# Performance work log

Measured on AMD Instinct MI355X. Metric: run time of the kernel, lower is better.

## Reference

```python
"""One inference step (1 layer) of a hybrid chunk-causal streaming encoder.

Layer (pre-RMSNorm, plain residual adds):
  x += 1/2 * SwiGLU_1(RMSNorm(x))                       (macaron half-step FFN)
  h  = RMSNorm(x); z = h @ W_in                         (ONE combined projection)
       z -> [conv GLU in (2*D_CONV) | q (16x64) | k (4x64) | v (4x64) | gates (2*D_MODEL)]
  branch A (Conformer conv): GLU -> causal depthwise conv (31) -> LayerNorm(channels) -> swish -> proj to D_MODEL
  branch B: sliding-window GQA with per-head attention sinks, partial rotary (first 16 of 64 dims,
            theta 500000), window of 128 frames rounded to 2 whole chunks before the own chunk
  x += (sigmoid(gA) * yA + sigmoid(gB) * yB) @ W_out     (gated merge + one output projection)
  x += 1/2 * SwiGLU_2(RMSNorm(x))
  x += sigmoid(RMSNorm(x) @ W_pg) * (p[i] @ W_pe)        (per-layer input embedding)
Final RMSNorm.

Inputs:  x_prompt (BATCH, SEQ, D_MODEL), x_sample (DEC_BATCH, DEC_SEQ, D_MODEL),
         p_prompt (DEPTH, BATCH, SEQ, 256), p_sample (DEPTH, DEC_BATCH, DEC_SEQ, 256),
         state_conv (DEPTH, DEC_BATCH, 30, D_CONV)            last 30 GLU outputs (conv input rows)
         cache_k, cache_v (DEPTH, DEC_BATCH, min(WINDOW, PAST_LEN), N_KV, HEAD_DIM)  rotated K / V rows
Returns (y_prompt, y_sample,
         new_k_prompt (DEPTH, BATCH, WINDOW, N_KV, HEAD_DIM), new_v_prompt (same),
         new_conv_prompt (DEPTH, BATCH, 30, D_CONV),
         new_k_sample (DEPTH, DEC_BATCH, min(WINDOW, PAST_LEN), N_KV, HEAD_DIM), new_v_sample (same),
         new_conv_sample (DEPTH, DEC_BATCH, 30, D_CONV))
"""
import jax, jax.numpy as jnp
from jax import lax

D_MODEL = 2048
BATCH = 2
SEQ = 4096
DEPTH = 1
DEC_BATCH = 8
DEC_SEQ = 64
PAST_LEN = 1024

CHUNK = 64
D_PLE = 256
D_FF = 5504
D_CONV = D_MODEL // 2
CONV_WIDTH = 31
HEAD_DIM = 64
N_HEADS = (D_MODEL // 2) // HEAD_DIM
N_KV = 4
GROUP = N_HEADS // N_KV
ROT_DIM = HEAD_DIM // 4
ROPE_THETA = 500000.0
WINDOW = 128
W_CHUNKS = WINDOW // CHUNK
EPS = 1e-6
Q_W = N_HEADS * HEAD_DIM
KV_W = N_KV * HEAD_DIM
IN_SPLITS = (D_CONV, 2 * D_CONV, 2 * D_CONV + Q_W, 2 * D_CONV + Q_W + KV_W,
             2 * D_CONV + Q_W + 2 * KV_W, 2 * D_CONV + Q_W + 2 * KV_W + D_MODEL)
IN_COLS = 2 * D_CONV + Q_W + 2 * KV_W + 2 * D_MODEL
NEG = -1e30


def rms_norm(x, g):
    xf = x.astype(jnp.float32)
    y = xf * lax.rsqrt(jnp.mean(xf * xf, -1, keepdims=True) + EPS)
    return (y * g.astype(jnp.float32)).astype(x.dtype)


def layer_norm(x, g, b):
    xf = x.astype(jnp.float32)
    mu = jnp.mean(xf, -1, keepdims=True)
    xc = xf - mu
    y = xc * lax.rsqrt(jnp.mean(xc * xc, -1, keepdims=True) + EPS)
    return (y * g.astype(jnp.float32) + b.astype(jnp.float32)).astype(x.dtype)


def swiglu(x, w_gu, w_down):
    g, u = jnp.split(x @ w_gu, 2, axis=-1)
    return (jax.nn.silu(g) * u) @ w_down


def rotary(x, pos):
    half = ROT_DIM // 2
    inv = ROPE_THETA ** (-jnp.arange(0, ROT_DIM, 2, dtype=jnp.float32) / ROT_DIM)
    ang = pos.astype(jnp.float32)[:, None] * inv[None, :]
    cos = jnp.cos(ang)[:, None, :]
    sin = jnp.sin(ang)[:, None, :]
    xr = x[..., :ROT_DIM].astype(jnp.float32)
    x1, x2 = xr[..., :half], xr[..., half:]
    rot = jnp.concatenate([x1 * cos - x2 * sin, x2 * cos + x1 * sin], -1)
    return jnp.concatenate([rot.astype(x.dtype), x[..., ROT_DIM:]], -1)


def depthwise_causal_conv(u_ext, w, b):
    y = lax.conv_general_dilated(u_ext, w[:, None, :], (1,), 'VALID',
                                 dimension_numbers=('NWC', 'WIO', 'NWC'),
                                 feature_group_count=u_ext.shape[-1])
    return y + b


def sink_attention(q, k, v, sinks, mask):
    s = jnp.einsum('...qhgd,...khd->...hgqk', q, k).astype(jnp.float32) * (HEAD_DIM ** -0.5)
    if mask is not None:
        s = jnp.where(mask, s, NEG)
    sink = jnp.broadcast_to(sinks.astype(jnp.float32)[..., None, None], s.shape[:-1] + (1,))
    p = jax.nn.softmax(jnp.concatenate([s, sink], -1), axis=-1)[..., :-1]
    return jnp.einsum('...hgqk,...khd->...qhgd', p.astype(v.dtype), v)


def window_attention_prompt(q, k, v, sinks):
    n, t = q.shape[:2]
    nc = t // CHUNK
    qb = q.reshape(n, nc, CHUNK, N_KV, GROUP, HEAD_DIM)
    pad = ((0, 0), (W_CHUNKS * CHUNK, 0), (0, 0), (0, 0))
    kp = jnp.pad(k, pad).reshape(n, nc + W_CHUNKS, CHUNK, N_KV, HEAD_DIM)
    vp = jnp.pad(v, pad).reshape(n, nc + W_CHUNKS, CHUNK, N_KV, HEAD_DIM)
    kb = jnp.concatenate([kp[:, j:j + nc] for j in range(W_CHUNKS + 1)], axis=2)
    vb = jnp.concatenate([vp[:, j:j + nc] for j in range(W_CHUNKS + 1)], axis=2)
    key_chunk = (jnp.arange(nc)[:, None]
                 + (jnp.arange((W_CHUNKS + 1) * CHUNK) // CHUNK)[None, :] - W_CHUNKS)
    mask = (key_chunk >= 0)[:, None, None, None, :]
    o = sink_attention(qb, kb, vb, sinks, mask)
    return o.reshape(n, t, Q_W)


def layer(x, pe, pos, conv_past, k_past, v_past,
          ffn1_norm, ffn1_w_gu, ffn1_w_down, mix_norm, w_in, conv_w, conv_b, conv_ln_g, conv_ln_b,
          conv_w_out, attn_sinks, attn_w_out, w_out, ffn2_norm, ffn2_w_gu, ffn2_w_down,
          ple_norm, ple_w_gate, ple_w_proj):
    n, t = x.shape[:2]
    x = x + 0.5 * swiglu(rms_norm(x, ffn1_norm), ffn1_w_gu, ffn1_w_down)
    h = rms_norm(x, mix_norm)
    a_lin, a_gate, q, k, v, g_conv, g_attn = jnp.split(h @ w_in, IN_SPLITS, axis=-1)
    u = a_lin * jax.nn.sigmoid(a_gate)
    u_ext = jnp.concatenate([conv_past, u], axis=1)
    y_conv = jax.nn.silu(layer_norm(depthwise_causal_conv(u_ext, conv_w, conv_b),
                                    conv_ln_g, conv_ln_b)) @ conv_w_out
    new_conv = u_ext[:, -(CONV_WIDTH - 1):]
    q = rotary(q.reshape(n, t, N_HEADS, HEAD_DIM), pos)
    k = rotary(k.reshape(n, t, N_KV, HEAD_DIM), pos)
    v = v.reshape(n, t, N_KV, HEAD_DIM)
    sinks = attn_sinks.reshape(N_KV, GROUP)
    if k_past is None:
        o = window_attention_prompt(q, k, v, sinks)
        new_k, new_v = k[:, -WINDOW:], v[:, -WINDOW:]
    else:
        kc = jnp.concatenate([k_past, k], axis=1)
        vc = jnp.concatenate([v_past, v], axis=1)
        o = sink_attention(q.reshape(n, t, N_KV, GROUP, HEAD_DIM), kc, vc, sinks, None)
        o = o.reshape(n, t, Q_W)
        w_rows = k_past.shape[1]
        new_k, new_v = kc[:, -w_rows:], vc[:, -w_rows:]
    y_attn = o @ attn_w_out
    x = x + (jax.nn.sigmoid(g_conv) * y_conv + jax.nn.sigmoid(g_attn) * y_attn) @ w_out
    x = x + 0.5 * swiglu(rms_norm(x, ffn2_norm), ffn2_w_gu, ffn2_w_down)
    x = x + jax.nn.sigmoid(rms_norm(x, ple_norm) @ ple_w_gate) * (pe @ ple_w_proj)
    return x, new_conv, new_k, new_v


def setup_inputs(seed: int = 0) -> dict:
    key = jax.random.key(seed)
    ks = iter(jax.random.split(key, 40))
    f32 = jnp.float32
    w_rows = min(WINDOW, PAST_LEN)

    def nrm(shape, scale=1.0):
        return jax.random.normal(next(ks), shape, f32) * scale

    def gain(shape):
        return 1.0 + nrm(shape, 0.02)

    return {
        "x_prompt": nrm((BATCH, SEQ, D_MODEL)),
        "x_sample": nrm((DEC_BATCH, DEC_SEQ, D_MODEL)),
        "p_prompt": nrm((DEPTH, BATCH, SEQ, D_PLE)),
        "p_sample": nrm((DEPTH, DEC_BATCH, DEC_SEQ, D_PLE)),
        "state_conv": nrm((DEPTH, DEC_BATCH, CONV_WIDTH - 1, D_CONV)),
        "cache_k": nrm((DEPTH, DEC_BATCH, w_rows, N_KV, HEAD_DIM)),
        "cache_v": nrm((DEPTH, DEC_BATCH, w_rows, N_KV, HEAD_DIM)),
        "ffn1_norm": gain((DEPTH, D_MODEL)),
        "ffn1_w_gu": nrm((DEPTH, D_MODEL, 2 * D_FF), D_MODEL ** -0.5),
        "ffn1_w_down": nrm((DEPTH, D_FF, D_MODEL), D_FF ** -0.5),
        "mix_norm": gain((DEPTH, D_MODEL)),
        "w_in": nrm((DEPTH, D_MODEL, IN_COLS), D_MODEL ** -0.5),
        "conv_w": nrm((DEPTH, CONV_WIDTH, D_CONV), CONV_WIDTH ** -0.5),
        "conv_b": nrm((DEPTH, D_CONV), 0.02),
        "conv_ln_g": gain((DEPTH, D_CONV)),
        "conv_ln_b": nrm((DEPTH, D_CONV), 0.02),
        "conv_w_out": nrm((DEPTH, D_CONV, D_MODEL), D_CONV ** -0.5),
        "attn_sinks": nrm((DEPTH, N_HEADS), 0.5),
        "attn_w_out": nrm((DEPTH, Q_W, D_MODEL), Q_W ** -0.5),
        "w_out": nrm((DEPTH, D_MODEL, D_MODEL), D_MODEL ** -0.5),
        "ffn2_norm": gain((DEPTH, D_MODEL)),
        "ffn2_w_gu": nrm((DEPTH, D_MODEL, 2 * D_FF), D_MODEL ** -0.5),
        "ffn2_w_down": nrm((DEPTH, D_FF, D_MODEL), D_FF ** -0.5),
        "ple_norm": gain((DEPTH, D_MODEL)),
        "ple_w_gate": nrm((DEPTH, D_MODEL, D_MODEL), D_MODEL ** -0.5),
        "ple_w_proj": nrm((DEPTH, D_PLE, D_MODEL), D_PLE ** -0.5),
        "final_norm": gain((D_MODEL,)),
    }


def reference(x_prompt, x_sample, p_prompt, p_sample, state_conv, cache_k, cache_v,
              ffn1_norm, ffn1_w_gu, ffn1_w_down, mix_norm, w_in, conv_w, conv_b, conv_ln_g, conv_ln_b,
              conv_w_out, attn_sinks, attn_w_out, w_out, ffn2_norm, ffn2_w_gu, ffn2_w_down,
              ple_norm, ple_w_gate, ple_w_proj, final_norm):
    pos_p = jnp.arange(x_prompt.shape[1], dtype=jnp.int32)
    pos_s = PAST_LEN + jnp.arange(x_sample.shape[1], dtype=jnp.int32)
    zero_conv = jnp.zeros((x_prompt.shape[0], CONV_WIDTH - 1, D_CONV), x_prompt.dtype)
    hp, hs = x_prompt, x_sample
    kp_l, vp_l, cp_l, ks_l, vs_l, cs_l = [], [], [], [], [], []
    for i in range(DEPTH):
        w = (ffn1_norm[i], ffn1_w_gu[i], ffn1_w_down[i], mix_norm[i], w_in[i], conv_w[i], conv_b[i],
             conv_ln_g[i], conv_ln_b[i], conv_w_out[i], attn_sinks[i], attn_w_out[i], w_out[i],
             ffn2_norm[i], ffn2_w_gu[i], ffn2_w_down[i], ple_norm[i], ple_w_gate[i], ple_w_proj[i])
        hp, c_p, k_p, v_p = layer(hp, p_prompt[i], pos_p, zero_conv, None, None, *w)
        hs, c_s, k_s, v_s = layer(hs, p_sample[i], pos_s, state_conv[i], cache_k[i], cache_v[i], *w)
        kp_l.append(k_p); vp_l.append(v_p); cp_l.append(c_p)
        ks_l.append(k_s); vs_l.append(v_s); cs_l.append(c_s)
    y_prompt = rms_norm(hp, final_norm)
    y_sample = rms_norm(hs, final_norm)
    return (y_prompt, y_sample, jnp.stack(kp_l), jnp.stack(vp_l), jnp.stack(cp_l),
            jnp.stack(ks_l), jnp.stack(vs_l), jnp.stack(cs_l))
```

## Files before the change

kernel.hip:

```cpp
#include <hip/hip_runtime.h>
#include <hip/hip_cooperative_groups.h>
#include <cstdio>
#include <cstdint>
namespace cg = cooperative_groups;

#ifndef MK_N_LAUNCHES
#define MK_N_LAUNCHES 1
#endif

#define GAS __attribute__((address_space(1)))
#define LAS __attribute__((address_space(3)))
typedef unsigned short bf16_t;
typedef short bf16x8 __attribute__((ext_vector_type(8)));
typedef float f32x4 __attribute__((ext_vector_type(4)));
typedef float f32x2 __attribute__((ext_vector_type(2)));
typedef float f32x16 __attribute__((ext_vector_type(16)));
typedef unsigned u32x4 __attribute__((ext_vector_type(4)));
typedef unsigned u32x2 __attribute__((ext_vector_type(2)));

constexpr int DM = 2048, DFF = 5504, DCONV = 1024, QW = 1024, KVW = 256, INC = 7680, DPLE = 256;
constexpr int SEQ = 4096, DSEQ = 64, NBP = 2, NBS = 8, CW = 31, WIN = 128;
constexpr int MP = NBP * SEQ, MS = NBS * DSEQ, M = MP + MS;
constexpr int PAST = 1024;
constexpr float EPS = 1e-6f;
// ... 556 lines not shown
#pragma unroll
                    for (int n = 0; n < 2; ++n)
#pragma unroll
                        for (int j = 0; j < 4; ++j) h[n * 4 + j] = (acc[ai][0][m][n][j] * r) * fsigmoid(acc[ai][1][m][n][j] * r);
                    u32x4 w; w.x = cvt_pk_bf16(h[0], h[1]); w.y = cvt_pk_bf16(h[2], h[3]); w.z = cvt_pk_bf16(h[4], h[5]); w.w = cvt_pk_bf16(h[6], h[7]);
                    *(u32x4*)(U + (size_t)urow(row) * DCONV + ch0) = w;
                    float* dst = nullptr;
                    if (!samp) { const int t = row & (SEQ - 1), b = row >> 12; if (t >= SEQ - 30) dst = out + OFF_CP + (size_t)(b * 30 + t - (SEQ - 30)) * DCONV + ch0; }
                    else { const int sr = row - MP, t = sr & 63, b = sr >> 6; if (t >= DSEQ - 30) dst = out + OFF_CS + (size_t)(b * 30 + t - (DSEQ - 30)) * DCONV + ch0; }
                    if (dst) { *(f32x4*)dst = (f32x4){h[0], h[1], h[2], h[3]}; *(f32x4*)(dst + 4) = (f32x4){h[4], h[5], h[6], h[7]}; }
                }
        } else if (pn < 13) {
            const bool isq = pn < 12;
            bf16_t* O = isq ? Q : Kb; const int ld = isq ? QW : KVW; const int tcol = isq ? (pn - 8) * 256 : 0;
            const bool rot = ((wc & 1) == 0) && (fq < 2);
            const float qs = isq ? 0.125f : 1.0f;
#pragma unroll
            for (int ai = 0; ai < 2; ++ai)
#pragma unroll
                for (int m = 0; m < 4; ++m) {
                    const int row = row0 + ai * 128 + m * 16; const float r = rs[ai][m] * qs;
                    int pidx, t, b; if (!samp) { t = row & (SEQ - 1); b = row >> 12; pidx = t; } else { const int sr = row - MP; t = sr & 63; b = sr >> 6; pidx = SEQ + t; }
                    float* kdst = nullptr;
                    if (!isq) { if (!samp) { if (t >= SEQ - WIN) kdst = out + OFF_KP + (size_t)(b * WIN + t - (SEQ - WIN)) * KVW; } else kdst = out + OFF_KS + (size_t)(b * WIN + 64 + t) * KVW; }
                    f32x4 cs = (f32x4){1.f, 1.f, 1.f, 1.f}, sn = (f32x4){0.f, 0.f, 0.f, 0.f};
                    if (rot) {
                        const float pf = (float)(pidx < SEQ ? pidx : PAST + (pidx - SEQ));
#pragma unroll
                        for (int j = 0; j < 4; ++j) {
                            const float ch = fq ? RV_HI[4 + j] : RV_HI[j], cl = fq ? RV_LO[4 + j] : RV_LO[j];
                            const float p = pf * ch, e = __builtin_fmaf(pf, ch, -p) + pf * cl;
                            const float rev = (p - __builtin_floorf(p)) + e;
                            cs[j] = __builtin_amdgcn_cosf(rev); sn[j] = __builtin_amdgcn_sinf(rev);
                        }
                    }
#pragma unroll
                    for (int bj = 0; bj < 2; ++bj) {
                        const f32x4 v0 = acc[ai][bj][m][0] * r, v1 = acc[ai][bj][m][1] * r;
                        const int cbase = tcol + bj * 128 + wc * 32;
                        if (rot) {
                            const f32x4 o1 = v0 * cs - v1 * sn, o2 = v1 * cs + v0 * sn;
                            u32x2 w1, w2; w1.x = cvt_pk_bf16(o1[0], o1[1]); w1.y = cvt_pk_bf16(o1[2], o1[3]); w2.x = cvt_pk_bf16(o2[0], o2[1]); w2.y = cvt_pk_bf16(o2[2], o2[3]);
                            *(u32x2*)(O + (size_t)row * ld + cbase + 4 * fq) = w1; *(u32x2*)(O + (size_t)row * ld + cbase + 8 + 4 * fq) = w2;
                            if (kdst) { *(f32x4*)(kdst + cbase + 4 * fq) = o1; *(f32x4*)(kdst + cbase + 8 + 4 * fq) = o2; }
                        } else {
                            u32x4 w; w.x = cvt_pk_bf16(v0[0], v0[1]); w.y = cvt_pk_bf16(v0[2], v0[3]); w.z = cvt_pk_bf16(v1[0], v1[1]); w.w = cvt_pk_bf16(v1[2], v1[3]);
                            *(u32x4*)(O + (size_t)row * ld + cbase + 8 * fq) = w;
                            if (kdst) { *(f32x4*)(kdst + cbase + 8 * fq) = v0; *(f32x4*)(kdst + cbase + 8 * fq + 4) = v1; }
                        }
                    }
                }
        } else if (pn == 13) {
#pragma unroll
            for (int ai = 0; ai < 2; ++ai)
#pragma unroll
                for (int m = 0; m < 4; ++m) {
                    const int row = row0 + ai * 128 + m * 16; const float r = rs[ai][m];
                    float* vdst = nullptr;
                    if (!samp) { const int t = row & (SEQ - 1), b = row >> 12; if (t >= SEQ - WIN) vdst = out + OFF_VP + (size_t)(b * WIN + t - (SEQ - WIN)) * KVW; }
                    else { const int sr = row - MP, t = sr & 63, b = sr >> 6; vdst = out + OFF_VS + (size_t)(b * WIN + 64 + t) * KVW; }
#pragma unroll
                    for (int bj = 0; bj < 2; ++bj) {
                        const f32x4 v0 = acc[ai][bj][m][0] * r, v1 = acc[ai][bj][m][1] * r; const int c = bj * 128 + wc * 32 + 8 * fq;
                        u32x4 w; w.x = cvt_pk_bf16(v0[0], v0[1]); w.y = cvt_pk_bf16(v0[2], v0[3]); w.z = cvt_pk_bf16(v1[0], v1[1]); w.w = cvt_pk_bf16(v1[2], v1[3]);
                        *(u32x4*)(Vb + (size_t)row * KVW + c) = w;
                        if (vdst) { *(f32x4*)(vdst + c) = v0; *(f32x4*)(vdst + c + 4) = v1; }
                    }
                }
        } else {
            bf16_t* O = pn < 22 ? GA : GB; const int tcol = (pn < 22 ? pn - 14 : pn - 22) * 256;
#pragma unroll
            for (int ai = 0; ai < 2; ++ai)
#pragma unroll
                for (int m = 0; m < 4; ++m) {
                    const int row = row0 + ai * 128 + m * 16; const float r = rs[ai][m];
#pragma unroll
                    for (int bj = 0; bj < 2; ++bj) {
                        float h[8];
#pragma unroll
                        for (int n = 0; n < 2; ++n)
#pragma unroll
                            for (int j = 0; j < 4; ++j) h[n * 4 + j] = fsigmoid(acc[ai][bj][m][n][j] * r);
                        u32x4 w; w.x = cvt_pk_bf16(h[0], h[1]); w.y = cvt_pk_bf16(h[2], h[3]); w.z = cvt_pk_bf16(h[4], h[5]); w.w = cvt_pk_bf16(h[6], h[7]);
                        *(u32x4*)(O + (size_t)row * DM + tcol + bj * 128 + wc * 32 + 8 * fq) = w;
                    }
                }
        }
    }
};

#define XB_TMO      128
#define XB_XCNT(j)  (256  + 64 * (j))
#define XB_XSUB(j)  (1280 + 64 * (j))
#define XB_XGEN(j)  (2304 + 64 * (j))
#define XB_TOP      3328
#define XB_TOPGEN   3392
#define XCD_BAR_WORDS 3456
#define XB_SPIN_CAP (1u << 18)
__device__ __forceinline__ unsigned xb_ld(unsigned* p)              { return __hip_atomic_load(p, __ATOMIC_RELAXED, __HIP_MEMORY_SCOPE_AGENT); }
__device__ __forceinline__ unsigned xb_add(unsigned* p, unsigned v) { return __hip_atomic_fetch_add(p, v, __ATOMIC_RELAXED, __HIP_MEMORY_SCOPE_AGENT); }
__device__ __forceinline__ unsigned xb_xcc_id() { return (unsigned)__builtin_amdgcn_s_getreg((3 << 11) | 20) & 0xFu; }
#define XB_SPIN(cond, bar) do { unsigned _sp = 0; while (cond) { __builtin_amdgcn_s_sleep(1); \
    if ((++_sp & 255u) == 0u) { if (xb_ld(&(bar)[XB_TMO])) break; if (_sp > XB_SPIN_CAP) { atomicAdd(&(bar)[XB_TMO], 1u); break; } } } } while (0)
struct XcdBarrier { unsigned* bar; unsigned x; volatile LAS unsigned* st; };
__device__ __forceinline__ bool xb_leader(int wave_id) { return wave_id == 0 && __builtin_amdgcn_mbcnt_hi(~0u, __builtin_amdgcn_mbcnt_lo(~0u, 0u)) == 0u; }
__device__ __forceinline__ XcdBarrier xcd_barrier_post(unsigned* bar, volatile LAS unsigned* st) {
    XcdBarrier b; b.bar = bar; b.x = xb_xcc_id(); b.st = st;
    if (threadIdx.x == 0) (void)xb_add(&bar[XB_XCNT(b.x)], 1u);
    return b;
}
__device__ __forceinline__ void xcd_barrier_complete(unsigned* bar, unsigned x, unsigned& nloc, unsigned& nx) {
    const unsigned G = gridDim.x * gridDim.y * gridDim.z;
    unsigned sum, cnt, mine, sp = 0u;
    for (;;) {
        sum = 0u; cnt = 0u; mine = 0u;
#pragma unroll
        for (unsigned j = 0; j < 16; ++j) { const unsigned c = xb_ld(&bar[XB_XCNT(j)]); sum += c; cnt += (c > 0u) ? 1u : 0u; mine = (j == x) ? c : mine; }
        if (sum == G) break;
        __builtin_amdgcn_s_sleep(1);
        if ((++sp & 255u) == 0u) { if (xb_ld(&bar[XB_TMO])) break; if (sp > XB_SPIN_CAP) { atomicAdd(&bar[XB_TMO], 1u); break; } }
    }
    nloc = mine > 0u ? mine : 1u; nx = cnt > 0u ? cnt : 1u;
}
__device__ __forceinline__ void xcd_barrier(const XcdBarrier& b, int wave_id) {
    asm volatile("s_waitcnt vmcnt(0)" ::: "memory");
    __syncthreads();
    if (xb_leader(wave_id)) {
        unsigned* bar = b.bar;
        __builtin_amdgcn_s_waitcnt(0);
        unsigned nloc = b.st[0], nx = b.st[1];
        if (nloc == 0u) { xcd_barrier_complete(bar, b.x, nloc, nx); b.st[0] = nloc; b.st[1] = nx; }
        const unsigned old = xb_add(&bar[XB_XSUB(b.x)], 1u);
        const unsigned gen = old / nloc;
        if (old + 1u == (gen + 1u) * nloc) {
            __builtin_amdgcn_fence(__ATOMIC_RELEASE, "agent");
            asm volatile("s_waitcnt vmcnt(0)" ::: "memory");
            const unsigned og = xb_add(&bar[XB_TOP], 1u);
            const unsigned tg = og / nx;
            if (og + 1u == (tg + 1u) * nx) xb_add(&bar[XB_TOPGEN], 1u);
            else XB_SPIN(xb_ld(&bar[XB_TOPGEN]) == tg, bar);
            __builtin_amdgcn_fence(__ATOMIC_ACQUIRE, "agent");
            xb_add(&bar[XB_XGEN(b.x)], 1u);
            asm volatile("s_waitcnt vmcnt(0)" ::: "memory");
        } else {
            XB_SPIN(xb_ld(&bar[XB_XGEN(b.x)]) == gen, bar);
            __builtin_amdgcn_fence(__ATOMIC_ACQUIRE, "agent");
            asm volatile("s_waitcnt vmcnt(0)" ::: "memory");
        }
    }
    __syncthreads();
}

#define LDS_WAIT() asm volatile("s_waitcnt lgkmcnt(0)" ::: "memory")
__device__ __forceinline__ float wave_sum(float v) {
#pragma unroll
    for (int o = 1; o < 64; o <<= 1) v += __shfl_xor(v, o);
    return v;
}
struct Args { const float* in[27]; float* out; unsigned char* ws; int ph_lo, ph_hi, coop, pad; };

__global__ void __launch_bounds__(NWAVES * 64, 2) mk_fwd(Args args) {
    extern __shared__ __attribute__((aligned(16))) unsigned char lds_raw[];
    LAS unsigned char* lds = (LAS unsigned char*)lds_raw;
    volatile LAS unsigned* MISC = (volatile LAS unsigned*)(lds + MISC_OFF);
    const int wave0 = __builtin_amdgcn_readfirstlane(threadIdx.x >> 6);
    const int G = gridDim.x, bx = blockIdx.x;
#define PHASE_IDS int lane_p = __builtin_amdgcn_mbcnt_hi(~0u, __builtin_amdgcn_mbcnt_lo(~0u, 0u)); asm volatile("" : "+v"(lane_p)); const int lane = lane_p, wave = wave0, tid = wave * 64 + lane; (void)lane; (void)wave; (void)tid
    unsigned char* ws = args.ws; float* out = args.out;
    unsigned* ctl = (unsigned*)(ws + WS_CTL);
    const float* x_p = args.in[0]; const float* x_s = args.in[1]; const float* p_p = args.in[2]; const float* p_s = args.in[3];
    const float* state_conv = args.in[4]; const float* cache_k = args.in[5]; const float* cache_v = args.in[6];
    bf16_t* Wgu1 = (bf16_t*)(ws + WS_WGU1); bf16_t* Wd1 = (bf16_t*)(ws + WS_WD1); bf16_t* Win = (bf16_t*)(ws + WS_WIN);
    bf16_t* Wcat = (bf16_t*)(ws + WS_WCO); bf16_t* Wout = (bf16_t*)(ws + WS_WOUT);
    static_assert(WS_WAO - WS_WCO == (size_t)DM * DCONV * 2 && WS_WOUT - WS_WCO == (size_t)DM * DM * 2, "Wcat");
    bf16_t* Wgu2 = (bf16_t*)(ws + WS_WGU2); bf16_t* Wd2 = (bf16_t*)(ws + WS_WD2); bf16_t* Wpg = (bf16_t*)(ws + WS_WPG); bf16_t* Wpe = (bf16_t*)(ws + WS_WPE);
    bf16_t* XB = (bf16_t*)(ws + WS_XB);
    bf16_t* CAO = (bf16_t*)(ws + WS_WD1);
    static_assert(WS_WCO - WS_WD1 >= (size_t)2 * M * DCONV * 2, "cA | o overlay"); bf16_t* PB = (bf16_t*)(ws + WS_PB);
    float* cosT = (float*)(ws + WS_ROPE); float* sinT = cosT + 4160 * 8;
    float* SS0 = (float*)(ws + WS_SS); float* SS1 = (float*)(ws + WS_SS + SS_BYTES); float* SS2 = (float*)(ws + WS_SS + 2 * SS_BYTES);
    float* SS3 = (float*)(ws + WS_SS + 3 * SS_BYTES); float* SS4 = (float*)(ws + WS_SS + 4 * SS_BYTES);
    unsigned char* R = ws + WS_R;
    bf16_t* HID = (bf16_t*)R; bf16_t* UB = (bf16_t*)(R + R_U); bf16_t* QB = (bf16_t*)(R + R_Q); bf16_t* KB = (bf16_t*)(R + R_K); bf16_t* VB = (bf16_t*)(R + R_V);
    bf16_t* GA = (bf16_t*)(R + R_GA); bf16_t* GB = (bf16_t*)(R + R_GB); bf16_t* MG = (bf16_t*)R;
    static_assert(R_GA >= (size_t)M * DM * 2, "merged overlay");
    bf16_t* PROJ = (bf16_t*)(ws + WS_PROJ);
    float* SLAB = (float*)(ws + WS_SLAB); unsigned* FLAG = ctl + CW_FLAG;

    for (int u = threadIdx.x; u < (LDS_BYTES - LDSCTL_OFF) / 4; u += NWAVES * 64) ((LAS unsigned*)(lds + LDSCTL_OFF))[u] = 0u;
    __syncthreads();
    XcdBarrier bar; bar.bar = ctl + CW_BAR; bar.x = 0; bar.st = nullptr;
    if (args.coop) bar = xcd_barrier_post(ctl + CW_BAR, MISC + 8);
    const int lo = args.ph_lo, hi = args.ph_hi;
#define IN(k) (lo <= (k) && (k) < hi)
#define SEAM(k) do { if (IN(k) && IN((k) + 1)) xcd_barrier(bar, wave0); } while (0)

    constexpr int I_GU = (DM / 64) * (2 * DFF / 64), I_D = (DFF / 64) * (DM / 64), I_IN = (DM / 64) * (INC / 64), I_C = (DCONV / 64) * (DM / 64),
                  I_O = (DM / 64) * (DM / 64), I_PE = (DPLE / 64) * (DM / 64);
#define RUN_ITEMS(PICK, NIT, GW, NGW_) do { float va[64], vb[64]; int it = (GW); \
        if (it < (NIT)) { TItem ta = PICK(it); titem_load(ta, lane, va); \
            for (;;) { const int it2 = it + (NGW_); TItem tb = ta; \
                if (it2 < (NIT)) { tb = PICK(it2); titem_load(tb, lane, vb); } \
                titem_store(ta, lane, va, lds + wave * 9216); \
                if (it2 >= (NIT)) break; \
                const int it3 = it2 + (NGW_); \
                if (it3 < (NIT)) { ta = PICK(it3); titem_load(ta, lane, va); } \
                titem_store(tb, lane, vb, lds + wave * 9216); \
                if (it3 >= (NIT)) break; \
                it = it3; } } } while (0)
    if (IN(0)) {
        PHASE_IDS;
        const int gw = bx * NWAVES + wave, NGW = G * NWAVES;
        const int NITEMS_A = I_GU + I_IN + I_O + I_PE + ((G == 256) ? 0 : I_D + 2 * I_C + I_O);
        auto pick = [&](int it) -> TItem {
            int r = it;
            if (r < I_GU) return TItem{args.in[8], Wgu1, args.in[7], DM, 2 * DFF, 1, r, DM, 0}; r -= I_GU;
            if (r < I_IN) return TItem{args.in[11], Win, args.in[10], DM, INC, 2, r, DM, 0}; r -= I_IN;
            if (r < I_O) return TItem{args.in[24], Wpg, args.in[23], DM, DM, 0, r, DM, 0}; r -= I_O;
            if (r < I_PE) return TItem{args.in[25], Wpe, nullptr, DPLE, DM, 0, r, DPLE, 0}; r -= I_PE;
            if (r < I_D) return TItem{args.in[9], Wd1, nullptr, DFF, DM, 0, r, DFF, 0}; r -= I_D;
            if (r < I_C) return TItem{args.in[16], Wcat, nullptr, DCONV, DM, 0, r, DM, 0}; r -= I_C;
            if (r < I_C) return TItem{args.in[18], Wcat, nullptr, QW, DM, 0, r, DM, DCONV}; r -= I_C;
            return TItem{args.in[19], Wout, nullptr, DM, DM, 0, r, DM, 0};
        };
        RUN_ITEMS(pick, NITEMS_A, gw, NGW);
        for (int row = gw; row < M; row += NGW) {
            const float* xr = row < MP ? x_p + (size_t)row * DM : x_s + (size_t)(row - MP) * DM;
            f32x4 v[8]; float s = 0.f;
#pragma unroll
            for (int j = 0; j < 8; ++j) { v[j] = ((const f32x4*)xr)[lane + 64 * j]; s += (v[j][0] * v[j][0] + v[j][1] * v[j][1]) + (v[j][2] * v[j][2] + v[j][3] * v[j][3]); }
            s = wave_sum(s);
#pragma unroll
            for (int j = 0; j < 8; ++j) { u32x2 w; w.x = cvt_pk_bf16(v[j][0], v[j][1]); w.y = cvt_pk_bf16(v[j][2], v[j][3]); ((u32x2*)(XB + (size_t)row * DM))[lane + 64 * j] = w; }
            if (lane < 32) SS0[(size_t)row * 32 + lane] = (lane == 0) ? s : 0.f;
            const float* pr = row < MP ? p_p + (size_t)row * DPLE : p_s + (size_t)(row - MP) * DPLE;
            const f32x4 pv = ((const f32x4*)pr)[lane]; u32x2 w; w.x = cvt_pk_bf16(pv[0], pv[1]); w.y = cvt_pk_bf16(pv[2], pv[3]);
            ((u32x2*)(PB + (size_t)row * DPLE))[lane] = w;
        }
        for (int e = bx * 512 + tid; e < NBS * 64 * KVW / 4; e += G * 512) {
            const int b = e / (64 * KVW / 4), r = e % (64 * KVW / 4);
            ((f32x4*)(out + OFF_KS + (size_t)b * WIN * KVW))[r] = ((const f32x4*)(cache_k + (size_t)(b * WIN + 64) * KVW))[r];
            ((f32x4*)(out + OFF_VS + (size_t)b * WIN * KVW))[r] = ((const f32x4*)(cache_v + (size_t)(b * WIN + 64) * KVW))[r];
        }
        if (args.coop == 2) { cg::this_grid().sync(); }
        SEAM(0);
    }

    if (IN(1)) {
        pg8::Gemm g{XB, Wgu1, M, 2 * DFF, DM}; pg8::StaticOrder S; S.init(M, 2 * DFF, DM, G, bx);
        EpiSwiGLU E{SideWork{args.in[9], args.in[16], args.in[18], args.in[19], ws, (G == 256) ? SIDE_ITEMS : 0, G, bx}, SS0, HID, (const LAS float*)(lds + RST_OFF)};
        pg8::gemm_phase<EpiSwiGLU, pg8::StaticOrder, true, true>(lds, wave0, g, S, E);
        {
            const int ntiles = (M / 256) * (2 * DFF / 256), full = ntiles / G, first = ntiles - full * G;
            if (bx >= first) {
                PHASE_IDS;
                auto pick2 = [&](int it) -> TItem {
                    if (it < I_GU) return TItem{args.in[21], Wgu2, args.in[20], DM, 2 * DFF, 1, it, DM, 0};
                    return TItem{args.in[22], Wd2, nullptr, DFF, DM, 0, it - I_GU, DFF, 0};
                };
                RUN_ITEMS(pick2, I_GU, (bx - first) * NWAVES + wave, (G - first) * NWAVES);
            }
        }
        SEAM(1);
    }
    if (IN(2)) {
        pg8::Gemm g{HID, Wd1, M, DM, DFF}; pg8::StreamK S; S.init(DFF, G, bx);
        EpiResid E{XB, SS1, 0.5f};
        pg8::gemm_phase<EpiResid, pg8::StreamK, true, true>(lds, wave0, g, S, E, SLAB, FLAG);
        SEAM(2);
    }
    if (IN(3)) {
        { PHASE_IDS;
        for (int e = bx * 512 + tid; e < (NBP + NBS) * 30 * (DCONV / 2); e += G * 512) {
            const int sq = e / (30 * (DCONV / 2)), rem = e % (30 * (DCONV / 2)), r = rem / (DCONV / 2), c2 = rem % (DCONV / 2);
            unsigned val = 0u; int ur;
            if (sq < NBP) ur = sq * (SEQ + 30) + r;
            else { const int sb = sq - NBP; ur = NBP * (SEQ + 30) + sb * (DSEQ + 30) + r; const f32x2 sv = *(const f32x2*)(state_conv + (size_t)(sb * 30 + r) * DCONV + 2 * c2); val = cvt_pk_bf16(sv[0], sv[1]); }
            ((unsigned*)UB)[(size_t)ur * (DCONV / 2) + c2] = val;
        }
        }
        pg8::Gemm g{XB, Win, M, INC, DM}; pg8::StaticOrder S; S.init(M, INC, DM, G, bx);
        EpiIn E{SS1, (const LAS float*)(lds + RST_OFF), UB, QB, KB, VB, GA, GB, cosT, sinT, out};
        pg8::gemm_phase<EpiIn, pg8::StaticOrder, true, true>(lds, wave0, g, S, E);
        SEAM(3);
    }
    if (IN(4)) {
        PHASE_IDS;
        constexpr int N_ATT = 136 * 4, N_CONV = M / 8;
        for (int item = bx; item < N_ATT; item += G) {
            {
                const bf16_t* KBp = KB; const bf16_t* VBp = VB; const bf16_t* QBp = QB; bf16_t* OBp = CAO + DCONV; const float* ckp = cache_k; const float* cvp = cache_v;
                const int cidx = item >> 2, kvh = item & 3;
                const bool samp = cidx >= 128;
                const int b = samp ? cidx - 128 : cidx >> 6, c = samp ? 2 : (cidx & 63);
                const int qrow0 = samp ? MP + b * 64 : b * SEQ + c * 64;
                LAS bf16_t* Ks = (LAS bf16_t*)lds;
                LAS bf16_t* Vt = (LAS bf16_t*)(lds + 192 * 72 * 2);
#pragma unroll
                for (int it = 0; it < 3; ++it) {
                    const int idx = it * 512 + tid, key = idx >> 3, ch = idx & 7;
                    u32x4 w = (u32x4){0u, 0u, 0u, 0u};
                    if (samp && key < 128) {
                        const float* src = ckp + ((size_t)(b * WIN + key) * 4 + kvh) * 64 + ch * 8;
                        const f32x4 a = *(const f32x4*)src, bb = *(const f32x4*)(src + 4);
                        w.x = cvt_pk_bf16(a[0], a[1]); w.y = cvt_pk_bf16(a[2], a[3]); w.z = cvt_pk_bf16(bb[0], bb[1]); w.w = cvt_pk_bf16(bb[2], bb[3]);
                    } else {
                        const int kc = c - 2 + (key >> 6);
                        if (kc >= 0) { const int grow = samp ? MP + b * 64 + (key - 128) : b * SEQ + kc * 64 + (key & 63);
                            w = *(const u32x4*)(KBp + (size_t)grow * KVW + kvh * 64 + ch * 8); }
                    }
                    *(LAS u32x4*)(Ks + key * 72 + ch * 8) = w;
                }
#pragma unroll
                for (int it = 0; it < 3; ++it) {
                    const int blk = it * 8 + wave, key = (blk % 3) * 64 + lane, j = blk / 3;
                    u32x4 w = (u32x4){0u, 0u, 0u, 0u};
                    if (samp && key < 128) {
                        const float* src = cvp + ((size_t)(b * WIN + key) * 4 + kvh) * 64 + j * 8;
                        const f32x4 a = *(const f32x4*)src, bb = *(const f32x4*)(src + 4);
                        w.x = cvt_pk_bf16(a[0], a[1]); w.y = cvt_pk_bf16(a[2], a[3]); w.z = cvt_pk_bf16(bb[0], bb[1]); w.w = cvt_pk_bf16(bb[2], bb[3]);
                    } else {
                        const int kc = c - 2 + (key >> 6);
                        if (kc >= 0) { const int grow = samp ? MP + b * 64 + (key - 128) : b * SEQ + kc * 64 + (key & 63);
                            w = *(const u32x4*)(VBp + (size_t)grow * KVW + kvh * 64 + j * 8); }
                    }
                    const int kp = (key & ~15) | swap23(key & 15);
#pragma unroll
                    for (int i = 0; i < 4; ++i) { Vt[(8 * j + 2 * i) * 200 + kp] = (bf16_t)(w[i] & 0xffffu); Vt[(8 * j + 2 * i + 1) * 200 + kp] = (bf16_t)(w[i] >> 16); }
                }
                const int r32 = lane & 31, hi = lane >> 5;
                const int head = kvh * 4 + (wave >> 1), qrow = qrow0 + 32 * (wave & 1) + r32;
                bf16x8 qr[4];
#pragma unroll
                for (int ks = 0; ks < 4; ++ks) qr[ks] = *(const bf16x8*)(QBp + (size_t)qrow * QW + head * 64 + ks * 16 + hi * 8);
                const float sink = args.in[17][head];
                __syncthreads();
                f32x16 p[6];
                const int kb0 = samp ? 0 : (c >= 2 ? 0 : (c == 1 ? 2 : 4));
#pragma unroll
                for (int kb = 0; kb < 6; ++kb) {
                    f32x16 a = {};
#pragma unroll
                    for (int ks = 0; ks < 4; ++ks) {
                        const bf16x8 kf = *(const LAS bf16x8*)(Ks + (kb * 32 + r32) * 72 + ks * 16 + hi * 8);
                        a = __builtin_amdgcn_mfma_f32_32x32x16_bf16(kf, qr[ks], a, 0, 0, 0);
                    }
                    p[kb] = a;
                }
                float mx = sink;
#pragma unroll
                for (int kb = 0; kb < 6; ++kb) { if (kb >= kb0) {
#pragma unroll
                    for (int r = 0; r < 16; ++r) mx = fmaxf(mx, p[kb][r]); } }
                mx = fmaxf(mx, __shfl_xor(mx, 32));
                float l = 0.f;
#pragma unroll
                for (int kb = 0; kb < 6; ++kb) {
#pragma unroll
                    for (int r = 0; r < 16; ++r) { const float e = (kb >= kb0) ? __expf(p[kb][r] - mx) : 0.f; p[kb][r] = e; l += e; } }
                l += __shfl_xor(l, 32);
                l += __expf(sink - mx);
                const float rl = 1.0f / l;
                f32x16 o[2] = {{}, {}};
#pragma unroll
                for (int kb = 0; kb < 6; ++kb)
#pragma unroll
                    for (int j = 0; j < 2; ++j) {
                        u32x4 pw; pw.x = cvt_pk_bf16(p[kb][8 * j + 0], p[kb][8 * j + 1]); pw.y = cvt_pk_bf16(p[kb][8 * j + 2], p[kb][8 * j + 3]);
                        pw.z = cvt_pk_bf16(p[kb][8 * j + 4], p[kb][8 * j + 5]); pw.w = cvt_pk_bf16(p[kb][8 * j + 6], p[kb][8 * j + 7]);
                        const bf16x8 pf = __builtin_bit_cast(bf16x8, pw);
#pragma unroll
                        for (int db = 0; db < 2; ++db) {
                            const bf16x8 vf = *(const LAS bf16x8*)(Vt + (db * 32 + r32) * 200 + kb * 32 + j * 16 + hi * 8);
                            o[db] = __builtin_amdgcn_mfma_f32_32x32x16_bf16(vf, pf, o[db], 0, 0, 0);
                        }
                    }
#pragma unroll
                for (int db = 0; db < 2; ++db)
#pragma unroll
                    for (int i = 0; i < 4; ++i) {
                        u32x2 w; w.x = cvt_pk_bf16(o[db][4 * i] * rl, o[db][4 * i + 1] * rl); w.y = cvt_pk_bf16(o[db][4 * i + 2] * rl, o[db][4 * i + 3] * rl);
                        *(u32x2*)(OBp + (size_t)qrow * DM + head * 64 + db * 32 + 8 * i + 4 * hi) = w;
                    }
                __syncthreads();
            }
        }
        {
            const int c0 = 2 * tid;
            float w0[31], w1[31];
#pragma unroll
            for (int j = 0; j < 31; ++j) { const f32x2 wv = *(const f32x2*)(args.in[12] + (size_t)j * DCONV + c0); w0[j] = wv[0]; w1[j] = wv[1]; }
            const f32x2 bv = *(const f32x2*)(args.in[13] + c0), lg = *(const f32x2*)(args.in[14] + c0), lb = *(const f32x2*)(args.in[15] + c0);
            const unsigned* U32 = (const unsigned*)UB;
            const bool heavy = (G == 256) && bx < 32; const int cu0 = (G == 256) ? (heavy ? bx : 64 + (bx - 32)) : bx, cstep = (G == 256) ? (heavy ? 32 : 224) : G, cend = (G == 256) ? (heavy ? 64 : N_CONV) : N_CONV;
            for (int cu = cu0; cu < cend; cu += cstep) {
                bf16_t* CAp = CAO;
                const int row0 = cu * 8, ur0 = urow(row0) - 30;
                float y0[8], y1[8];
#pragma unroll
                for (int r = 0; r < 8; ++r) { y0[r] = bv[0]; y1[r] = bv[1]; }
#pragma unroll
                for (int wi = 0; wi < 38; ++wi) {
                    const unsigned uv = U32[(size_t)(ur0 + wi) * (DCONV / 2) + tid];
                    const float a0 = bf2f(uv & 0xffffu), a1 = __uint_as_float(uv & 0xffff0000u);
#pragma unroll
                    for (int r = 0; r < 8; ++r) { const int j = wi - r; if (j >= 0 && j < 31) { y0[r] += w0[j] * a0; y1[r] += w1[j] * a1; } }
                }
                LAS float* red = (LAS float*)lds;
                float s1[8], s2[8];
#pragma unroll
                for (int r = 0; r < 8; ++r) { s1[r] = wave_sum(y0[r] + y1[r]); s2[r] = wave_sum(y0[r] * y0[r] + y1[r] * y1[r]); }
                if (lane == 0) {
#pragma unroll
                    for (int r = 0; r < 8; ++r) { red[wave * 16 + r] = s1[r]; red[wave * 16 + 8 + r] = s2[r]; } }
                __syncthreads();
#pragma unroll
                for (int r = 0; r < 8; ++r) {
                    float a = 0.f, q = 0.f;
#pragma unroll
                    for (int w = 0; w < 8; ++w) { a += red[w * 16 + r]; q += red[w * 16 + 8 + r]; }
                    const float mu = a * (1.0f / DCONV), var = fmaxf(q * (1.0f / DCONV) - mu * mu, 0.f), rstd = rsqrtf(var + EPS);
                    const float z0 = (y0[r] - mu) * rstd * lg[0] + lb[0], z1 = (y1[r] - mu) * rstd * lg[1] + lb[1];
                    *(unsigned*)(CAp + (size_t)(row0 + r) * DM + c0) = cvt_pk_bf16(z0 * fsigmoid(z0), z1 * fsigmoid(z1));
                }
                __syncthreads();
            }
        }
        SEAM(4);
    }
    if (IN(5)) {
        pg8::StreamK S; S.init(DM, G, bx);
        pg8::Gemm g{CAO, Wcat, M, DM, DM}; EpiMerge E{GA, GB, MG};
        pg8::gemm_phase<EpiMerge, pg8::StreamK, true, true, 16>(lds, wave0, g, S, E, SLAB, FLAG + 512);
        SEAM(5);
    }
    if (IN(6)) {
        pg8::Gemm g{MG, Wout, M, DM, DM}; pg8::StreamK S; S.init(DM, G, bx);
        EpiResid E{XB, SS2, 1.0f};
        pg8::gemm_phase<EpiResid, pg8::StreamK, true, true>(lds, wave0, g, S, E, SLAB, FLAG + 1536);
        SEAM(6);
    }
    if (IN(7)) {
        pg8::Gemm g{XB, Wgu2, M, 2 * DFF, DM}; pg8::StaticOrder S; S.init(M, 2 * DFF, DM, G, bx);
        EpiSwiGLU E{SideWork{nullptr, nullptr, nullptr, nullptr, ws, 0, G, bx}, SS2, HID, (const LAS float*)(lds + RST_OFF)};
        pg8::gemm_phase<EpiSwiGLU, pg8::StaticOrder, true, true>(lds, wave0, g, S, E);
        {
            const int ntiles = (M / 256) * (2 * DFF / 256), full = ntiles / G, first = ntiles - full * G;
            if (bx >= first) {
                PHASE_IDS;
                auto pick3 = [&](int it) -> TItem { return TItem{args.in[22], Wd2, nullptr, DFF, DM, 0, it, DFF, 0}; };
                RUN_ITEMS(pick3, I_D, (bx - first) * NWAVES + wave, (G - first) * NWAVES);
                __syncthreads();
            }
            pg8::Gemm g2{PB, Wpe, M, DM, DPLE}; pg8::SlackOrder S2; S2.init(DPLE, G, first, bx);
            EpiBf16 E2{PROJ};
            pg8::gemm_phase<EpiBf16, pg8::SlackOrder, true, true>(lds, wave0, g2, S2, E2);
        }
        SEAM(7);
    }
    if (IN(8)) {
        pg8::Gemm g{HID, Wd2, M, DM, DFF}; pg8::StreamK S; S.init(DFF, G, bx);
        EpiResid E{XB, SS3, 0.5f};
        pg8::gemm_phase<EpiResid, pg8::StreamK, true, true>(lds, wave0, g, S, E, SLAB, FLAG + 2048);
        SEAM(8);
    }
    if (IN(9)) {
        pg8::Gemm g{XB, Wpg, M, DM, DM}; pg8::StreamK S; S.init(DM, G, bx);
        EpiPle E{SS3, (bf16_t*)R, XB, PROJ, (const LAS float*)(lds + RST_OFF), SS4};
        pg8::gemm_phase<EpiPle, pg8::StreamK, true, true>(lds, wave0, g, S, E, SLAB, FLAG + 2560);
        SEAM(9);
    }
    if (IN(10)) {
        PHASE_IDS;
        const float* fn = args.in[26];
        pg8::StreamK S; S.init(DM, G, bx); pg8::Unit u;
        for (int i = 0; S.next(i, u); ++i) {
            if (u.kind == 1) continue;
            const f32x4 gn = *(const f32x4*)(fn + u.pn * 256 + 4 * lane);
            const f32x4* pp = (const f32x4*)(SS4 + (size_t)(u.pm * 256 + wave * 32 + (lane & 31)) * 32);
            f32x4 a4 = pp[0];
#pragma unroll
            for (int j = 1; j < 8; ++j) a4 += pp[j];
            const float rs_l = rsqrtf(((a4[0] + a4[1]) + (a4[2] + a4[3])) * (1.0f / DM) + EPS);
            const u32x2* q0 = (const u32x2*)((const bf16_t*)R + (size_t)(u.pm * 256 + wave * 32) * DM + u.pn * 256) + lane;
            f32x4* p0 = (f32x4*)(out + (size_t)(u.pm * 256 + wave * 32) * DM + u.pn * 256) + lane;
#pragma unroll
            for (int r0 = 0; r0 < 32; r0 += 8) {
                u32x2 v[8];
#pragma unroll
                for (int k = 0; k < 8; ++k) v[k] = q0[(size_t)(r0 + k) * (DM / 4)];
#pragma unroll
                for (int k = 0; k < 8; ++k) { const float rs = __shfl(rs_l, r0 + k);
                    const f32x4 xv = (f32x4){bf2f(v[k].x & 0xffffu), __uint_as_float(v[k].x & 0xffff0000u), bf2f(v[k].y & 0xffffu), __uint_as_float(v[k].y & 0xffff0000u)};
                    p0[(size_t)(r0 + k) * (DM / 4)] = xv * rs * gn; }
            }
        }
    }
#undef IN
#undef SEAM
}

extern "C" void kernel_launch(void* const* d_in, const int* in_sizes, int n_in, void* d_out, int out_size, void* d_ws, size_t ws_size, hipStream_t stream) {
    static int grid = 0;
    if (grid == 0) {
        if (n_in != 27 || (size_t)out_size != OUT_TOTAL || ws_size < WS_END) {
            fprintf(stderr, "kernel_launch: unexpected shapes: n_in %d out %d ws %zu (need %zu)\n", n_in, out_size, ws_size, (size_t)WS_END); grid = -1; return; }
        int dev = 0, cus = 0, per_cu = 0;
        if (hipGetDevice(&dev) != hipSuccess || hipDeviceGetAttribute(&cus, hipDeviceAttributeMultiprocessorCount, dev) != hipSuccess) { grid = -1; return; }
        if (hipFuncSetAttribute((const void*)mk_fwd, hipFuncAttributeMaxDynamicSharedMemorySize, LDS_BYTES) != hipSuccess) { fprintf(stderr, "kernel_launch: hipFuncSetAttribute failed\n"); grid = -1; return; }
        if (hipOccupancyMaxActiveBlocksPerMultiprocessor(&per_cu, (const void*)mk_fwd, NWAVES * 64, LDS_BYTES) != hipSuccess || per_cu < 1) { fprintf(stderr, "kernel_launch: occupancy query failed (%d)\n", per_cu); (void)hipGetLastError(); grid = -1; return; }
        grid = cus * 1;
    }
    if (grid < 0) return;
    (void)hipMemsetAsync((char*)d_ws + WS_CTL, 0, CTL_ZERO_BYTES, stream);
    Args a{};
    for (int i = 0; i < 27; ++i) a.in[i] = (const float*)d_in[i];
    a.out = (float*)d_out; a.ws = (unsigned char*)d_ws;
#if MK_N_LAUNCHES == 1
    a.ph_lo = 0; a.ph_hi = 11; a.coop = 1;
    void* kargs[] = {&a};
    hipError_t e = hipLaunchCooperativeKernel((const void*)mk_fwd, dim3(grid), dim3(NWAVES * 64), kargs, LDS_BYTES, stream);
    if (e != hipSuccess) fprintf(stderr, "cooperative launch failed: %s (grid %d)\n", hipGetErrorString(e), grid);
#else
    for (int ph = 0; ph < 11; ++ph) {
        a.ph_lo = ph; a.ph_hi = ph + 1; a.coop = 0;
        hipLaunchKernelGGL(mk_fwd, dim3(grid), dim3(NWAVES * 64), LDS_BYTES, stream, a);
    }
#endif
}
```

Baseline: 1.599 ms.

## Widen depthwise conv tiles to 16 rows and move Wd2 prep into phase 1

The depthwise-conv/LayerNorm pass now gives each work unit 16 rows instead of 8. This reuses each loaded input row across more outputs, uses packed f32x2 FMAs, and reduces with DPP row sums plus a double-buffered LDS scratch, which removes one barrier per iteration. The heavy/light block split is reworked accordingly. Separately, the Wd2 transform items move from the phase-7 slack into the phase-1 slack (I_GU + I_D), so phase 7 no longer runs them. The trade-offs are higher register pressure (16x2 accumulators plus 31 weight pairs) and a different load balance.

```diff
diff --git a/kernel.hip b/kernel.hip
--- a/kernel.hip
+++ b/kernel.hip
@@ -732,6 +732,13 @@
 }
 
 #define LDS_WAIT() asm volatile("s_waitcnt lgkmcnt(0)" ::: "memory")
+__device__ __forceinline__ float row16_sum(float v) {
+    v += __int_as_float(__builtin_amdgcn_update_dpp(0, __float_as_int(v), 0x128, 0xF, 0xF, false));
+    v += __int_as_float(__builtin_amdgcn_update_dpp(0, __float_as_int(v), 0x124, 0xF, 0xF, false));
+    v += __int_as_float(__builtin_amdgcn_update_dpp(0, __float_as_int(v), 0x122, 0xF, 0xF, false));
+    v += __int_as_float(__builtin_amdgcn_update_dpp(0, __float_as_int(v), 0x121, 0xF, 0xF, false));
+    return v;
+}
 __device__ __forceinline__ float wave_sum(float v) {
 #pragma unroll
     for (int o = 1; o < 64; o <<= 1) v += __shfl_xor(v, o);
@@ -838,7 +845,7 @@
                     if (it < I_GU) return TItem{args.in[21], Wgu2, args.in[20], DM, 2 * DFF, 1, it, DM, 0};
                     return TItem{args.in[22], Wd2, nullptr, DFF, DM, 0, it - I_GU, DFF, 0};
                 };
-                RUN_ITEMS(pick2, I_GU, (bx - first) * NWAVES + wave, (G - first) * NWAVES);
+                RUN_ITEMS(pick2, I_GU + I_D, (bx - first) * NWAVES + wave, (G - first) * NWAVES);
             }
         }
         SEAM(1);
@@ -866,7 +873,7 @@
     }
     if (IN(4)) {
         PHASE_IDS;
-        constexpr int N_ATT = 136 * 4, N_CONV = M / 8;
+        constexpr int N_ATT = 136 * 4, N_CONV = M / 16;
         for (int item = bx; item < N_ATT; item += G) {
             {
                 const bf16_t* KBp = KB; const bf16_t* VBp = VB; const bf16_t* QBp = QB; bf16_t* OBp = CAO + DCONV; const float* ckp = cache_k; const float* cvp = cache_v;
@@ -967,44 +974,50 @@
         }
         {
             const int c0 = 2 * tid;
-            float w0[31], w1[31];
-#pragma unroll
-            for (int j = 0; j < 31; ++j) { const f32x2 wv = *(const f32x2*)(args.in[12] + (size_t)j * DCONV + c0); w0[j] = wv[0]; w1[j] = wv[1]; }
+            f32x2 wt[31];
+#pragma unroll
+            for (int j = 0; j < 31; ++j) wt[j] = *(const f32x2*)(args.in[12] + (size_t)j * DCONV + c0);
             const f32x2 bv = *(const f32x2*)(args.in[13] + c0), lg = *(const f32x2*)(args.in[14] + c0), lb = *(const f32x2*)(args.in[15] + c0);
             const unsigned* U32 = (const unsigned*)UB;
-            const bool heavy = (G == 256) && bx < 32; const int cu0 = (G == 256) ? (heavy ? bx : 64 + (bx - 32)) : bx, cstep = (G == 256) ? (heavy ? 32 : 224) : G, cend = (G == 256) ? (heavy ? 64 : N_CONV) : N_CONV;
-            for (int cu = cu0; cu < cend; cu += cstep) {
+            const bool heavy = (G == 256) && bx < 32; const int cstep = (G == 256) ? (heavy ? N_CONV : 224) : G;
+            int it = 0;
+            for (int cu = bx; cu < N_CONV; cu += cstep, ++it) {
                 bf16_t* CAp = CAO;
-                const int row0 = cu * 8, ur0 = urow(row0) - 30;
-                float y0[8], y1[8];
-#pragma unroll
-                for (int r = 0; r < 8; ++r) { y0[r] = bv[0]; y1[r] = bv[1]; }
-#pragma unroll
-                for (int wi = 0; wi < 38; ++wi) {
+                const int row0 = cu * 16, ur0 = urow(row0) - 30;
+                f32x2 y[16];
+#pragma unroll
+                for (int r = 0; r < 16; ++r) y[r] = bv;
+#pragma unroll
+                for (int wi = 0; wi < 46; ++wi) {
                     const unsigned uv = U32[(size_t)(ur0 + wi) * (DCONV / 2) + tid];
-                    const float a0 = bf2f(uv & 0xffffu), a1 = __uint_as_float(uv & 0xffff0000u);
-#pragma unroll
-                    for (int r = 0; r < 8; ++r) { const int j = wi - r; if (j >= 0 && j < 31) { y0[r] += w0[j] * a0; y1[r] += w1[j] * a1; } }
-                }
-                LAS float* red = (LAS float*)lds;
-                float s1[8], s2[8];
-#pragma unroll
-                for (int r = 0; r < 8; ++r) { s1[r] = wave_sum(y0[r] + y1[r]); s2[r] = wave_sum(y0[r] * y0[r] + y1[r] * y1[r]); }
-                if (lane == 0) {
-#pragma unroll
-                    for (int r = 0; r < 8; ++r) { red[wave * 16 + r] = s1[r]; red[wave * 16 + 8 + r] = s2[r]; } }
+                    const f32x2 a = (f32x2){bf2f(uv & 0xffffu), __uint_as_float(uv & 0xffff0000u)};
+#pragma unroll
+                    for (int r = 0; r < 16; ++r) { const int j = wi - r; if (j >= 0 && j < 31) y[r] += wt[j] * a; }
+                }
+                LAS float* red = (LAS float*)lds + (it & 1) * 1024;
+                float st[32];
+#pragma unroll
+                for (int r = 0; r < 16; ++r) { st[r] = y[r][0] + y[r][1]; st[16 + r] = y[r][0] * y[r][0] + y[r][1] * y[r][1]; }
+#pragma unroll
+                for (int k = 0; k < 32; ++k) st[k] = row16_sum(st[k]);
+                if ((lane & 15) == 0) {
+#pragma unroll
+                    for (int k = 0; k < 32; k += 4) *(LAS f32x4*)(red + (wave * 4 + (lane >> 4)) * 32 + k) = (f32x4){st[k], st[k + 1], st[k + 2], st[k + 3]}; }
                 __syncthreads();
-#pragma unroll
-                for (int r = 0; r < 8; ++r) {
-                    float a = 0.f, q = 0.f;
-#pragma unroll
-                    for (int w = 0; w < 8; ++w) { a += red[w * 16 + r]; q += red[w * 16 + 8 + r]; }
-                    const float mu = a * (1.0f / DCONV), var = fmaxf(q * (1.0f / DCONV) - mu * mu, 0.f), rstd = rsqrtf(var + EPS);
-                    const float z0 = (y0[r] - mu) * rstd * lg[0] + lb[0], z1 = (y1[r] - mu) * rstd * lg[1] + lb[1];
+                float tot = 0.f;
+#pragma unroll
+                for (int p = 0; p < 16; ++p) tot += red[((lane >> 5) * 16 + p) * 32 + (lane & 31)];
+                tot += __shfl_xor(tot, 32);
+                const float s1v = __shfl(tot, lane & 15), s2v = __shfl(tot, 16 + (lane & 15));
+                const float mu_l = s1v * (1.0f / DCONV), var_l = fmaxf(s2v * (1.0f / DCONV) - mu_l * mu_l, 0.f), rstd_l = rsqrtf(var_l + EPS);
+#pragma unroll
+                for (int r = 0; r < 16; ++r) {
+                    const float mu = __int_as_float(__builtin_amdgcn_readlane(__float_as_int(mu_l), r)), rstd = __int_as_float(__builtin_amdgcn_readlane(__float_as_int(rstd_l), r));
+                    const float z0 = (y[r][0] - mu) * rstd * lg[0] + lb[0], z1 = (y[r][1] - mu) * rstd * lg[1] + lb[1];
                     *(unsigned*)(CAp + (size_t)(row0 + r) * DM + c0) = cvt_pk_bf16(z0 * fsigmoid(z0), z1 * fsigmoid(z1));
                 }
-                __syncthreads();
             }
+            __syncthreads();
         }
         SEAM(4);
     }
@@ -1026,12 +1039,6 @@
         pg8::gemm_phase<EpiSwiGLU, pg8::StaticOrder, true, true>(lds, wave0, g, S, E);
         {
             const int ntiles = (M / 256) * (2 * DFF / 256), full = ntiles / G, first = ntiles - full * G;
-            if (bx >= first) {
-                PHASE_IDS;
-                auto pick3 = [&](int it) -> TItem { return TItem{args.in[22], Wd2, nullptr, DFF, DM, 0, it, DFF, 0}; };
-                RUN_ITEMS(pick3, I_D, (bx - first) * NWAVES + wave, (G - first) * NWAVES);
-                __syncthreads();
-            }
             pg8::Gemm g2{PB, Wpe, M, DM, DPLE}; pg8::SlackOrder S2; S2.init(DPLE, G, first, bx);
             EpiBf16 E2{PROJ};
             pg8::gemm_phase<EpiBf16, pg8::SlackOrder, true, true>(lds, wave0, g2, S2, E2);
```

After: 1.588 ms. About the same (-0.7%).
